# Optimization experiments

Measured on AMD Instinct MI355X. Metric: run time of the kernel, lower is better.

Reference implementation:

```python
"""Hybrid decoder block: parallel head groups (Hymba-style) of FoX forgetting attention and xLSTM mLSTM,
then a SwiGLU FFN, then a Gemma-3n-style gated per-layer input embedding.

Inputs:  x (BATCH, SEQ, D_MODEL) float32, p (DEPTH, BATCH, SEQ, PLE_DIM) float32, per-layer weights stacked on a leading DEPTH axis.
Output:  (BATCH, SEQ, D_MODEL).
"""
import jax, jax.numpy as jnp
from jax import lax
import numpy as np

D_MODEL = 2048
BATCH = 4
SEQ = 4096
DEPTH = 1

PLE_DIM = 256
ATTN_HEADS = 8
ATTN_HEAD_DIM = 128
ATTN_BLOCK = 128
MLSTM_HEADS = 4
MLSTM_QK_DIM = 128
MLSTM_V_DIM = 256
MLSTM_CHUNK = 64
CONV_WIDTH = 4
ATTN_WIDTH = ATTN_HEADS * ATTN_HEAD_DIM
MLSTM_QK_WIDTH = MLSTM_HEADS * MLSTM_QK_DIM
MLSTM_WIDTH = MLSTM_HEADS * MLSTM_V_DIM
MIX_WIDTH = ATTN_WIDTH + MLSTM_WIDTH
D_FF = -(-8 * D_MODEL // (3 * 256)) * 256
IN_WIDTHS = (ATTN_WIDTH, ATTN_WIDTH, ATTN_WIDTH, ATTN_HEADS,
             MLSTM_QK_WIDTH, MLSTM_QK_WIDTH, MLSTM_WIDTH, MLSTM_HEADS, MLSTM_HEADS, MLSTM_WIDTH)
IN_COLS = sum(IN_WIDTHS)
EPS = 1e-6


def rms_norm(u, w):
    uf = u.astype(jnp.float32)
    y = uf * lax.rsqrt(jnp.mean(uf * uf, axis=-1, keepdims=True) + EPS)
    return y.astype(u.dtype) * w


def causal_dwconv(u, w, b):
    K, C = w.shape
    out = lax.conv_general_dilated(u, w[:, None, :], window_strides=(1,), padding=[(K - 1, 0)],
                                   dimension_numbers=('NWC', 'WIO', 'NWC'), feature_group_count=C)
    return out + b


def forgetting_attention(q, k, v, logf):
    B, S, H, d = q.shape
    q = q.transpose(0, 2, 1, 3)
    k = k.transpose(0, 2, 1, 3)
    v = v.transpose(0, 2, 1, 3)
    c = jnp.cumsum(logf, axis=1).transpose(0, 2, 1)
    kpos = jnp.arange(S)
    scale = d ** -0.5

    def block(bi):
        start = bi * ATTN_BLOCK
        qb = lax.dynamic_slice_in_dim(q, start, ATTN_BLOCK, axis=2)
        cb = lax.dynamic_slice_in_dim(c, start, ATTN_BLOCK, axis=2)
        s = jnp.einsum('bhqd,bhkd->bhqk', qb, k).astype(jnp.float32) * scale
        s = s + cb[..., :, None] - c[..., None, :]
        qpos = start + jnp.arange(ATTN_BLOCK)
        s = jnp.where(kpos[None, :] <= qpos[:, None], s, -jnp.inf)
        pr = jax.nn.softmax(s, axis=-1).astype(v.dtype)
        return jnp.einsum('bhqk,bhkd->bhqd', pr, v)

    o = lax.map(block, jnp.arange(S // ATTN_BLOCK))
    return o.transpose(1, 0, 3, 2, 4).reshape(B, S, H * d)


def mlstm_chunkwise(q, k, v, i_pre, logf):
    B, H, S, dk = q.shape
    dv = v.shape[-1]
    L = MLSTM_CHUNK
    NC = S // L
    qc = jnp.moveaxis(q.reshape(B, H, NC, L, dk), 2, 0)
    kc = jnp.moveaxis(k.reshape(B, H, NC, L, dk), 2, 0)
    vc = jnp.moveaxis(v.reshape(B, H, NC, L, dv), 2, 0)
    ic = jnp.moveaxis(i_pre.reshape(B, H, NC, L), 2, 0)
    fc = jnp.moveaxis(logf.reshape(B, H, NC, L), 2, 0)
    causal = jnp.tril(jnp.ones((L, L), dtype=bool))

    def step(carry, xs):
        C, n, m = carry
        qt, kt, vt, it, ft = xs
        b = jnp.cumsum(ft, axis=-1)
        D = b[..., :, None] - b[..., None, :] + it[..., None, :]
        D = jnp.where(causal, D, -jnp.inf)
        inter = b + m[..., None]
        m_t = jnp.maximum(inter, jnp.max(D, axis=-1))
        w_intra = jnp.exp(D - m_t[..., None])
        w_inter = jnp.exp(inter - m_t)
        s_qk = jnp.einsum('bhtd,bhsd->bhts', qt, kt) * w_intra
        num = jnp.einsum('bhts,bhsv->bhtv', s_qk, vt) + w_inter[..., None] * jnp.einsum('bhvd,bhtd->bhtv', C, qt)
        den = jnp.sum(s_qk, axis=-1) + w_inter * jnp.einsum('bhd,bhtd->bht', n, qt)
        h = num / jnp.maximum(jnp.abs(den), jnp.exp(-m_t))[..., None]
        bL = b[..., -1]
        g = bL[..., None] - b + it
        m_new = jnp.maximum(bL + m, jnp.max(g, axis=-1))
        ws = jnp.exp(g - m_new[..., None])
        wc = jnp.exp(bL + m - m_new)
        C_new = wc[..., None, None] * C + jnp.einsum('bhs,bhsv,bhsd->bhvd', ws, vt, kt)
        n_new = wc[..., None] * n + jnp.einsum('bhs,bhsd->bhd', ws, kt)
        return (C_new, n_new, m_new), h

    init = (jnp.zeros((B, H, dv, dk), jnp.float32), jnp.zeros((B, H, dk), jnp.float32), jnp.zeros((B, H), jnp.float32))
    _, hs = lax.scan(step, init, (qc, kc, vc, ic, fc))
    return jnp.moveaxis(hs, 0, 2).reshape(B, H, S, dv)


def setup_inputs(seed: int = 0) -> dict:
    key = jax.random.key(seed)
    ks = jax.random.split(key, 24)
    f32 = jnp.float32

    def nrm(k, shape, scale):
        return jax.random.normal(k, shape, f32) * scale

    def gain(k, shape):
        return 1.0 + 0.01 * jax.random.normal(k, shape, f32)

    return {
        'x': nrm(ks[0], (BATCH, SEQ, D_MODEL), 1.0),
        'p': nrm(ks[1], (DEPTH, BATCH, SEQ, PLE_DIM), 1.0),
        'w_norm_mix': gain(ks[2], (DEPTH, D_MODEL)),
        'w_in': nrm(ks[3], (DEPTH, D_MODEL, IN_COLS), D_MODEL ** -0.5),
        'fox_f_bias': jnp.linspace(1.0, 5.0, ATTN_HEADS, dtype=f32)[None, :] + nrm(ks[4], (DEPTH, ATTN_HEADS), 0.1),
        'q_norm_w': gain(ks[5], (DEPTH, ATTN_HEAD_DIM)),
        'k_norm_w': gain(ks[6], (DEPTH, ATTN_HEAD_DIM)),
        'mlstm_conv_w': nrm(ks[7], (DEPTH, CONV_WIDTH, 2 * MLSTM_QK_WIDTH), CONV_WIDTH ** -0.5),
        'mlstm_conv_b': nrm(ks[8], (DEPTH, 2 * MLSTM_QK_WIDTH), 0.01),
        'mlstm_i_bias': nrm(ks[9], (DEPTH, MLSTM_HEADS), 0.1),
        'mlstm_f_bias': jnp.linspace(3.0, 6.0, MLSTM_HEADS, dtype=f32)[None, :] + nrm(ks[10], (DEPTH, MLSTM_HEADS), 0.1),
        'mlstm_out_norm_w': gain(ks[11], (DEPTH, MLSTM_WIDTH)),
        'w_out': nrm(ks[12], (DEPTH, MIX_WIDTH, D_MODEL), MIX_WIDTH ** -0.5),
        'w_norm_ffn': gain(ks[13], (DEPTH, D_MODEL)),
        'w_ffn_gate': nrm(ks[14], (DEPTH, D_MODEL, D_FF), D_MODEL ** -0.5),
        'w_ffn_up': nrm(ks[15], (DEPTH, D_MODEL, D_FF), D_MODEL ** -0.5),
        'w_ffn_down': nrm(ks[16], (DEPTH, D_FF, D_MODEL), D_FF ** -0.5),
        'w_norm_ple': gain(ks[17], (DEPTH, D_MODEL)),
        'w_ple_gate': nrm(ks[18], (DEPTH, D_MODEL, D_MODEL), D_MODEL ** -0.5),
        'w_ple_proj': nrm(ks[19], (DEPTH, PLE_DIM, D_MODEL), PLE_DIM ** -0.5),
        'w_ple_post_norm': gain(ks[20], (DEPTH, D_MODEL)),
    }


def reference(x, p, w_norm_mix, w_in, fox_f_bias, q_norm_w, k_norm_w, mlstm_conv_w, mlstm_conv_b,
              mlstm_i_bias, mlstm_f_bias, mlstm_out_norm_w, w_out, w_norm_ffn, w_ffn_gate, w_ffn_up,
              w_ffn_down, w_norm_ple, w_ple_gate, w_ple_proj, w_ple_post_norm):
    B, S, _ = x.shape
    f32 = jnp.float32
    split_points = np.cumsum(IN_WIDTHS)[:-1].tolist()
    for i in range(DEPTH):
        h = rms_norm(x, w_norm_mix[i])
        proj = h @ w_in[i]
        aq, ak, av, af, mq, mk, mv, mi, mf, mo = jnp.split(proj, split_points, axis=-1)

        aq = rms_norm(aq.reshape(B, S, ATTN_HEADS, ATTN_HEAD_DIM), q_norm_w[i])
        ak = rms_norm(ak.reshape(B, S, ATTN_HEADS, ATTN_HEAD_DIM), k_norm_w[i])
        av = av.reshape(B, S, ATTN_HEADS, ATTN_HEAD_DIM)
        a_logf = jax.nn.log_sigmoid(af.astype(f32) + fox_f_bias[i].astype(f32))
        attn_out = forgetting_attention(aq, ak, av, a_logf)

        mqk = jax.nn.silu(causal_dwconv(jnp.concatenate([mq, mk], axis=-1), mlstm_conv_w[i], mlstm_conv_b[i]))
        mq, mk = jnp.split(mqk, 2, axis=-1)
        mq = mq.reshape(B, S, MLSTM_HEADS, MLSTM_QK_DIM).transpose(0, 2, 1, 3).astype(f32) * (MLSTM_QK_DIM ** -0.5)
        mk = mk.reshape(B, S, MLSTM_HEADS, MLSTM_QK_DIM).transpose(0, 2, 1, 3).astype(f32)
        mv = mv.reshape(B, S, MLSTM_HEADS, MLSTM_V_DIM).transpose(0, 2, 1, 3).astype(f32)
        m_i = (mi.astype(f32) + mlstm_i_bias[i].astype(f32)).transpose(0, 2, 1)
        m_logf = jax.nn.log_sigmoid(mf.astype(f32) + mlstm_f_bias[i].astype(f32)).transpose(0, 2, 1)
        ht = mlstm_chunkwise(mq, mk, mv, m_i, m_logf)
        ht = rms_norm(ht.transpose(0, 2, 1, 3), jnp.ones((), f32)).reshape(B, S, MLSTM_WIDTH)
        mlstm_out = (ht.astype(x.dtype) * mlstm_out_norm_w[i]) * jax.nn.sigmoid(mo)

        x = x + jnp.concatenate([attn_out, mlstm_out], axis=-1) @ w_out[i]

        h2 = rms_norm(x, w_norm_ffn[i])
        x = x + (jax.nn.silu(h2 @ w_ffn_gate[i]) * (h2 @ w_ffn_up[i])) @ w_ffn_down[i]

        gate = jax.nn.sigmoid(rms_norm(x, w_norm_ple[i]) @ w_ple_gate[i])
        e = rms_norm(p[i] @ w_ple_proj[i], w_ple_post_norm[i])
        x = x + gate * e
    return x
```

## Files before the change

### kernel.hip

```cpp
#include <hip/hip_runtime.h>
#include <hip/hip_cooperative_groups.h>
#include <hip/hip_bf16.h>
#include <cstdio>
#include <cstdint>
namespace cg = cooperative_groups;

constexpr int NB = 4, SEQ = 4096, DM = 2048, MROWS = NB * SEQ;
constexpr int PLE = 256, AH = 8, MH = 4, DFF = 5632, INC = 6160;
constexpr int PROJ_LD = 6144, NIN = 6400;
constexpr int PC_AQ = 0, PC_AK = 1024, PC_AV = 2048, PC_MQ = 3072, PC_MK = 3584, PC_MV = 4096, PC_MO = 5120;
constexpr float EPS = 1e-6f;
constexpr float LOG2E = 1.4426950408889634f;

typedef unsigned short bf16_t;
typedef float f32x4 __attribute__((ext_vector_type(4)));
typedef float f32x2 __attribute__((ext_vector_type(2)));
typedef unsigned u32x4 __attribute__((ext_vector_type(4)));
typedef unsigned u32x2 __attribute__((ext_vector_type(2)));
typedef __bf16 bf16x2_t __attribute__((ext_vector_type(2)));
__device__ __forceinline__ unsigned cvtpk2(float lo, float hi) { f32x2 v = {lo, hi}; bf16x2_t b = __builtin_convertvector(v, bf16x2_t); return __builtin_bit_cast(unsigned, b); }
__device__ __forceinline__ float bflo(unsigned w) { return __uint_as_float(w << 16); }
__device__ __forceinline__ float bfhi(unsigned w) { return __uint_as_float(w & 0xffff0000u); }
__device__ __forceinline__ float sigmoidf_(float x) { return __builtin_amdgcn_rcpf(1.f + __expf(-x)); }
namespace pg8 {
// ... 404 lines not shown
#define STEP(t, BUF, LASTCHK) do {                                                                                               \
        float ar = 0.f; if constexpr (MODE == 1) ar = cur.aux[AUX_AREF + (t)];                                                    \
        const bool last_ = LASTCHK && ((t) + 1 >= NT);                                                                            \
        if (last_) { SLOAD_H(nxt, MODE, 0); } else { SLOAD_H(cur, MODE, KBASE((t) + 1)); }                                         \
        SBAR(); qkt<BUF, MODE>(p0, p1, K_lds, ckl, r32, hi, S.qr); SBAR();                                                          \
        if (last_) { _Pragma("unroll") for (int d0 = 0; d0 < 8; ++d0) S.qr[d0] = load8(nxt.Q + (size_t)(nxt.P0 + wid * QBLK) * Pitch<MODE>::qp + (unsigned)(r32 * Pitch<MODE>::qp + d0 * 16 + hi * 8)); SBAR(); } \
        { const int kb_ = KBASE(t); if (kb_ + KVBLK - 1 > qlo) mask_tile<MODE>(p0, p1, qm - kb_); }                               \
        if constexpr (MODE == 0) { partialSM(p0, p1, m_reg, mn, al); RESC(al); finishSM(p0, p1, al, l_reg, pa0, pa1, pa2, pa3); }    \
        else { linScale(p0, p1, __builtin_amdgcn_exp2f(ar - m2row)); linFinish(p0, p1, l_reg, pa0, pa1, pa2, pa3); }               \
        SBAR(); pv_tile<BUF>(o, vb0, pa0, pa1, pa2, pa3); SBAR();                                                                 \
        VMW(); SWRITE_H((BUF) ^ 1);                                                                                               \
        __syncthreads(); } while (0)
    for (int t = 0; t < NT; t += 2) { STEP(t, 0, false); STEP(t + 1, 1, true); }
    { float lv = l_reg; if constexpr (MODE == 1) lv = fmaxf(fabsf(l_reg), cur.aux[AUX_MEXP + qlo + r32]);
      if (hi == 0) li_l[r32] = lv; }
    asm volatile("s_waitcnt lgkmcnt(0)" ::: "memory");
    float rli[16];
#pragma unroll
    for (int r = 0; r < 16; ++r) rli[r] = __builtin_amdgcn_rcpf(li_l[crow(r, hi)]);
    bf16* Ow = cur.O + (size_t)(qlo) * Pitch<MODE>::op;
#pragma unroll
    for (int r = 0; r < 16; ++r) { const int orow = crow(r, hi);
#pragma unroll
        for (int d0 = 0; d0 < 4; ++d0) { const float v = o[d0][r] * rli[r];
            const float vn = __shfl_xor(v, 1);
            if ((r32 & 1) == 0) *(unsigned*)(Ow + (unsigned)(orow * Pitch<MODE>::op + d0 * 32 + r32)) = cvtpk(v, vn); } }
    asm volatile("s_waitcnt lgkmcnt(0)" ::: "memory");
#undef RESC
#undef KBASE
#undef STEP
}
#define TRRD2(dst, base, off) asm volatile("ds_read_b64_tr_b16 %0, %1 offset:%2" : "=&v"(dst) : "v"(base), "i"(off) : "memory")
#define FRAG8(l, h) (bf16x8){l[0], l[1], l[2], l[3], h[0], h[1], h[2], h[3]}
struct StateRef { const bf16* K; const bf16* V; bf16* U; float* nU; float scale; int P0; };
__device__ __forceinline__ void mlstm_state_block(const StateRef& R, char* lds) {
    int tid0_ = threadIdx.x; asm volatile("" : "+v"(tid0_));
    const int tid = tid0_, wid = __builtin_amdgcn_readfirstlane(tid >> 6), lane = tid & 63, r32 = lane & 31, hi = lane >> 5;
    const int sr = tid >> 4, sc = (tid & 15) * 8, vst0 = v_st(sr, sc), vst1 = v_st(32 + sr, sc);
    bf16x8 sva0, sva1, svb0, svb1, sk0, sk1;
#define MS_LOAD(t) do { const bf16* vp_ = R.V + (size_t)(R.P0 + (t) * 64) * 6144; const bf16* kp_ = R.K + (size_t)(R.P0 + (t) * 64) * 512;                 \
        sva0 = load8(vp_ + (unsigned)(sr * 6144 + sc)); sva1 = load8(vp_ + (unsigned)((32 + sr) * 6144 + sc));                                          \
        svb0 = load8(vp_ + (unsigned)(sr * 6144 + 128 + sc)); svb1 = load8(vp_ + (unsigned)((32 + sr) * 6144 + 128 + sc));                              \
        sk0 = load8(kp_ + (unsigned)(sr * 512 + sc)); sk1 = load8(kp_ + (unsigned)((32 + sr) * 512 + sc)); } while (0)
#define MS_WRITE(b) do { char* B_ = lds + (b) * 49152; *(bf16x8*)(B_ + vst0) = sva0; *(bf16x8*)(B_ + vst1) = sva1; *(bf16x8*)(B_ + 16384 + vst0) = svb0;           \
        *(bf16x8*)(B_ + 16384 + vst1) = svb1; *(bf16x8*)(B_ + 32768 + vst0) = sk0; *(bf16x8*)(B_ + 32768 + vst1) = sk1; } while (0)
    f32x16 acc[4] = {}; f32x16 accn = {};
    const int half = wid >> 2, d0 = wid & 3;
    const int rb = (int)(uintptr_t)lds + v_rd_base(lane);
    const int vbw = rb + half * 16384 + d0 * 512, kbw = rb + 32768, knw = kbw + (wid & 3) * 512;
    const bf16x8 ones = {0x3F80, 0x3F80, 0x3F80, 0x3F80, 0x3F80, 0x3F80, 0x3F80, 0x3F80};
#define MS_KSTEP(BUF, ks) do { s16x4 bl, bh, al0, ah0, al1, ah1, al2, ah2, al3, ah3, nl, nh;                                                             \
        TRRD2(bl, vbw, (BUF) * 49152 + (ks) * 4096); TRRD2(bh, vbw, (BUF) * 49152 + (ks) * 4096 + 2048);                                                  \
        TRRD2(al0, kbw, (BUF) * 49152 + 0 * 512 + (ks) * 4096); TRRD2(ah0, kbw, (BUF) * 49152 + 0 * 512 + (ks) * 4096 + 2048);                            \
        TRRD2(al1, kbw, (BUF) * 49152 + 1 * 512 + (ks) * 4096); TRRD2(ah1, kbw, (BUF) * 49152 + 1 * 512 + (ks) * 4096 + 2048);                            \
        TRRD2(al2, kbw, (BUF) * 49152 + 2 * 512 + (ks) * 4096); TRRD2(ah2, kbw, (BUF) * 49152 + 2 * 512 + (ks) * 4096 + 2048);                            \
        TRRD2(al3, kbw, (BUF) * 49152 + 3 * 512 + (ks) * 4096); TRRD2(ah3, kbw, (BUF) * 49152 + 3 * 512 + (ks) * 4096 + 2048);                            \
        TRRD2(nl, knw, (BUF) * 49152 + (ks) * 4096); TRRD2(nh, knw, (BUF) * 49152 + (ks) * 4096 + 2048);                                                  \
        asm volatile("s_waitcnt lgkmcnt(0)" ::: "memory"); SBAR();                                                                                        \
        const bf16x8 bfr = FRAG8(bl, bh);                                                                                                                 \
        acc[0] = __builtin_amdgcn_mfma_f32_32x32x16_bf16(FRAG8(al0, ah0), bfr, acc[0], 0, 0, 0);                                                          \
        acc[1] = __builtin_amdgcn_mfma_f32_32x32x16_bf16(FRAG8(al1, ah1), bfr, acc[1], 0, 0, 0);                                                          \
        acc[2] = __builtin_amdgcn_mfma_f32_32x32x16_bf16(FRAG8(al2, ah2), bfr, acc[2], 0, 0, 0);                                                          \
        acc[3] = __builtin_amdgcn_mfma_f32_32x32x16_bf16(FRAG8(al3, ah3), bfr, acc[3], 0, 0, 0);                                                          \
        accn = __builtin_amdgcn_mfma_f32_32x32x16_bf16(FRAG8(nl, nh), ones, accn, 0, 0, 0); SBAR(); } while (0)
#define MS_TILE(t, BUF) do { if ((t) + 1 < 4) MS_LOAD((t) + 1); SBAR();                                                                                   \
        MS_KSTEP(BUF, 0); MS_KSTEP(BUF, 1); MS_KSTEP(BUF, 2); MS_KSTEP(BUF, 3);                                                                            \
        if ((t) + 1 < 4) { VMW(); MS_WRITE((BUF) ^ 1); } __syncthreads(); } while (0)
    MS_LOAD(0); VMW(); MS_WRITE(0); __syncthreads();
    MS_TILE(0, 0); MS_TILE(1, 1); MS_TILE(2, 0); MS_TILE(3, 1);
#pragma unroll
    for (int e0 = 0; e0 < 4; ++e0)
#pragma unroll
        for (int r = 0; r < 16; ++r) { const float v = acc[e0][r] * R.scale, vn = __shfl_xor(v, 1);
            if ((r32 & 1) == 0) *(unsigned*)(R.U + (unsigned)((32 * e0 + crow(r, hi)) * 256 + 128 * half + 32 * d0 + r32)) = cvtpk(v, vn); }
    if (wid < 4 && r32 == 0) {
#pragma unroll
        for (int r = 0; r < 16; ++r) R.nU[32 * wid + crow(r, hi)] = accn[r] * R.scale; }
#undef MS_LOAD
#undef MS_WRITE
#undef MS_KSTEP
#undef MS_TILE
}
__device__ __forceinline__ bf16x8 scale8(bf16x8 v, float w) {
    const u32x4 u = __builtin_bit_cast(u32x4, v); u32x4 r;
    r.x = cvtpk(::bflo(u.x) * w, ::bfhi(u.x) * w); r.y = cvtpk(::bflo(u.y) * w, ::bfhi(u.y) * w); r.z = cvtpk(::bflo(u.z) * w, ::bfhi(u.z) * w); r.w = cvtpk(::bflo(u.w) * w, ::bfhi(u.w) * w);
    return __builtin_bit_cast(bf16x8, r);
}
struct OutRef { const bf16* Q; const bf16* K; const bf16* V; const bf16* C; const float* nC; bf16* O; const float* aux; float aref, mprev; int P0; };
__device__ __forceinline__ void mlstm_out_pass(const OutRef& R, char* lds) {
    int tid0_ = threadIdx.x; asm volatile("" : "+v"(tid0_));
    const int tid = tid0_, wid = __builtin_amdgcn_readfirstlane(tid >> 6), lane = tid & 63, r32 = lane & 31, hi = lane >> 5;
    const int qlo = R.P0 + wid * QBLK, qm = qlo + r32 - 4 * hi;
    char* V_lds = lds; char* K_lds = lds + 2 * SHM_V;
    float* ws = (float*)(lds + OFF_WS) + wid * 64; float* li_l = ws; const float* ckl = nullptr;
    const int sr = tid >> 4, sc = (tid & 15) * 8, vst0 = v_st(sr, sc), vst1 = v_st(32 + sr, sc), kws = KSWZ(sr, sc * 2);
    const int vb0 = (int)(uintptr_t)V_lds + v_rd_base(lane);
    bf16x8 qr[8], st_v0, st_v1, st_k0, st_k1;
#pragma unroll
    for (int d0 = 0; d0 < 8; ++d0) qr[d0] = load8(R.Q + (size_t)qlo * 512 + (unsigned)(r32 * 512 + d0 * 16 + hi * 8));
    const float m2row = R.aux[qlo + r32];
    const float fr = __builtin_amdgcn_exp2f(R.aref - m2row), wst = __builtin_amdgcn_exp2f(R.mprev - m2row);
    float l_reg = 0.f; f32x16 o[4] = {}; f32x16 p0, p1; bf16x8 pa0, pa1, pa2, pa3;
#define MO_LOADKV(t) do { const bf16* vp_ = R.V + (size_t)(R.P0 + (t) * 64) * 6144; const bf16* kp_ = R.K + (size_t)(R.P0 + (t) * 64) * 512;               \
        st_v0 = load8(vp_ + (unsigned)(sr * 6144 + sc)); st_v1 = load8(vp_ + (unsigned)((32 + sr) * 6144 + sc));                                        \
        st_k0 = load8(kp_ + (unsigned)(sr * 512 + sc)); st_k1 = load8(kp_ + (unsigned)((32 + sr) * 512 + sc)); } while (0)
#define MO_LOADC(j) do { const bf16* cp_ = R.C + (size_t)((j) * 64) * 256; st_v0 = load8(cp_ + (unsigned)(sr * 256 + sc)); st_v1 = load8(cp_ + (unsigned)((32 + sr) * 256 + sc)); } while (0)
#define MO_WRITEV(b) do { *(bf16x8*)(V_lds + (b) * SHM_V + vst0) = st_v0; *(bf16x8*)(V_lds + (b) * SHM_V + vst1) = st_v1; } while (0)
#define MO_WRITEK(b) do { *(bf16x8*)(K_lds + (b) * SHM_K + kws) = st_k0; *(bf16x8*)(K_lds + (b) * SHM_K + kws + 32 * 256) = st_k1; } while (0)
    MO_LOADKV(0); VMW(); MO_WRITEV(0); MO_WRITEK(0); __syncthreads();
#define MO_STEP(i, BUF) do {                                                                                                                             \
        if ((i) + 1 < 4) MO_LOADKV((i) + 1); else if ((i) + 1 < 6) MO_LOADC((i) + 1 - 4);                                                                 \
        SBAR();                                                                                                                                         \
        if ((i) < 4) { qkt<BUF, 1>(p0, p1, K_lds, ckl, r32, hi, qr); SBAR();                                                                              \
            { const int kb_ = R.P0 + (i) * 64; if (kb_ + KVBLK - 1 > qlo) mask_tile<1>(p0, p1, qm - kb_); }                                                \
            linScale(p0, p1, fr); linFinish(p0, p1, l_reg, pa0, pa1, pa2, pa3); }                                                                         \
        else { pa0 = scale8(qr[4 * ((i) - 4) + 0], wst); pa1 = scale8(qr[4 * ((i) - 4) + 1], wst); pa2 = scale8(qr[4 * ((i) - 4) + 2], wst); pa3 = scale8(qr[4 * ((i) - 4) + 3], wst); } \
        SBAR(); pv_tile<BUF>(o, vb0, pa0, pa1, pa2, pa3); SBAR();                                                                                        \
        if ((i) + 1 < 6) { VMW(); MO_WRITEV((BUF) ^ 1); if ((i) + 1 < 4) MO_WRITEK((BUF) ^ 1); }                                                          \
        __syncthreads(); } while (0)
    MO_STEP(0, 0); MO_STEP(1, 1); MO_STEP(2, 0); MO_STEP(3, 1); MO_STEP(4, 0); MO_STEP(5, 1);
    { float qn = 0.f;
#pragma unroll
      for (int d0 = 0; d0 < 8; ++d0) { const u32x4 u = __builtin_bit_cast(u32x4, qr[d0]); const f32x4 na = *(const f32x4*)(R.nC + d0 * 16 + hi * 8), nb = *(const f32x4*)(R.nC + d0 * 16 + hi * 8 + 4);
          qn += ::bflo(u.x) * na[0] + ::bfhi(u.x) * na[1] + ::bflo(u.y) * na[2] + ::bfhi(u.y) * na[3] + ::bflo(u.z) * nb[0] + ::bfhi(u.z) * nb[1] + ::bflo(u.w) * nb[2] + ::bfhi(u.w) * nb[3]; }
      auto rr = __builtin_amdgcn_permlane32_swap(__float_as_uint(qn), __float_as_uint(qn), false, false);
      l_reg += wst * (__uint_as_float(rr[0]) + __uint_as_float(rr[1])); }
    { const float lv = fmaxf(fabsf(l_reg), R.aux[AUX_MEXP + qlo + r32]); if (hi == 0) li_l[r32] = lv; }
    asm volatile("s_waitcnt lgkmcnt(0)" ::: "memory");
    float rli[16];
#pragma unroll
    for (int r = 0; r < 16; ++r) rli[r] = __builtin_amdgcn_rcpf(li_l[crow(r, hi)]);
    bf16* Ow = R.O + (size_t)qlo * 1024;
#pragma unroll
    for (int r = 0; r < 16; ++r) { const int orow = crow(r, hi);
#pragma unroll
        for (int d0 = 0; d0 < 4; ++d0) { const float v = o[d0][r] * rli[r]; const float vn = __shfl_xor(v, 1);
            if ((r32 & 1) == 0) *(unsigned*)(Ow + (unsigned)(orow * 1024 + d0 * 32 + r32)) = cvtpk(v, vn); } }
    asm volatile("s_waitcnt lgkmcnt(0)" ::: "memory");
    __syncthreads();
#undef MO_LOADKV
#undef MO_LOADC
// ... 237 lines not shown
    for (int w = 0; w < wid; ++w) base += red[w];
    if (fox) {
        float* CK = (float*)(A.ws + WS_CK) + (size_t)(b * AH + h) * SEQ + 8 * tid;
#pragma unroll
        for (int i = 0; i < 8; ++i) CK[i] = -(base + lf[i]) * 11.313708498984761f;
    } else {
        const float ib = A.mi_bias[h];
        float a[8], lm[8]; float rm = -__builtin_inff();
#pragma unroll
        for (int i = 0; i < 8; ++i) { a[i] = (Gp[i * 16 + 8 + h] + ib) - (base + lf[i]); rm = fmaxf(rm, a[i]); lm[i] = rm; }
        float im = rm;
#pragma unroll
        for (int o = 1; o < 64; o <<= 1) { const float t = __shfl_up(im, o); if (lane >= o) im = fmaxf(im, t); }
        if (lane == 63) red[8 + wid] = im;
        __syncthreads();
        float ex = __shfl_up(im, 1); if (lane == 0) ex = -__builtin_inff();
        for (int w = 0; w < wid; ++w) ex = fmaxf(ex, red[8 + w]);
        const size_t o0 = (size_t)(b * MH + h) * SEQ + 8 * tid;
        float* A2 = (float*)(A.ws + WS_A2) + o0; float* M2 = (float*)(A.ws + WS_M2) + o0; float* ME = (float*)(A.ws + WS_MEXP) + o0;
#pragma unroll
        for (int i = 0; i < 8; ++i) { const float Mt = fmaxf(0.f, fmaxf(ex, lm[i])); A2[i] = a[i] * LOG2E; M2[i] = Mt * LOG2E; ME[i] = expf(-((base + lf[i]) + Mt)); }
        float tm = rm; tm = fmaxf(tm, __shfl_xor(tm, 1)); tm = fmaxf(tm, __shfl_xor(tm, 2)); tm = fmaxf(tm, __shfl_xor(tm, 4)); tm = fmaxf(tm, __shfl_xor(tm, 8)); tm = fmaxf(tm, __shfl_xor(tm, 16));
        if ((lane & 31) == 0) ((float*)(A.ws + WS_AREF))[(b * MH + h) * SEQ + (tid >> 5)] = tm * LOG2E;
    }
}
__device__ __forceinline__ void unpack8(const u32x4 w, float (&f)[8]) { f[0] = bflo(w.x); f[1] = bfhi(w.x); f[2] = bflo(w.y); f[3] = bfhi(w.y); f[4] = bflo(w.z); f[5] = bfhi(w.z); f[6] = bflo(w.w); f[7] = bfhi(w.w); }
__device__ __forceinline__ u32x4 pack8f(const float (&f)[8]) { u32x4 w; w.x = cvtpk2(f[0], f[1]); w.y = cvtpk2(f[2], f[3]); w.z = cvtpk2(f[4], f[5]); w.w = cvtpk2(f[6], f[7]); return w; }
__device__ __forceinline__ void qk_norm_rows(const Args& A, int gw, int NGW, int lane) {
    bf16_t* PROJ = (bf16_t*)(A.ws + WS_R1);
    const int d0 = (8 * lane) & 127;
    float qw[8], kw[8];
#pragma unroll
    for (int i = 0; i < 8; ++i) { qw[i] = A.q_norm_w[d0 + i]; kw[i] = A.k_norm_w[d0 + i]; }
    for (int m = gw; m < MROWS; m += NGW) {
        bf16_t* p = PROJ + (size_t)m * PROJ_LD + 8 * lane;
        u32x4 raw[4];
#pragma unroll
        for (int j = 0; j < 4; ++j) raw[j] = *(const u32x4*)(p + 512 * j);
#pragma unroll
        for (int j = 0; j < 4; ++j) { float f[8]; unpack8(raw[j], f); float s = 0.f;
#pragma unroll
            for (int i = 0; i < 8; ++i) s += f[i] * f[i];
            s += __shfl_xor(s, 1); s += __shfl_xor(s, 2); s += __shfl_xor(s, 4); s += __shfl_xor(s, 8);
            const float rs = 1.f / sqrtf(s * (1.f / 128.f) + EPS);
#pragma unroll
            for (int i = 0; i < 8; ++i) f[i] = f[i] * rs * (j < 2 ? qw[i] : kw[i]);
            *(u32x4*)(p + 512 * j) = pack8f(f); }
    }
}
template <int KPART> __device__ __forceinline__ void mconv_rows(const Args& A, int gw, int NGW, int lane) {
    const bf16_t* PROJ = (const bf16_t*)(A.ws + WS_R1) + (KPART ? PC_MK : PC_MQ) + 8 * lane;
    bf16_t* OUT = (bf16_t*)(A.ws + (KPART ? WS_MK : WS_MQ)) + 8 * lane;
    const int c0 = KPART * 512 + 8 * lane, hh = lane >> 4;
    float w[4][8], bb[8];
#pragma unroll
    for (int j = 0; j < 4; ++j)
#pragma unroll
        for (int i = 0; i < 8; ++i) w[j][i] = A.conv_w[j * 1024 + c0 + i];
#pragma unroll
    for (int i = 0; i < 8; ++i) bb[i] = A.conv_b[c0 + i];
    for (int m = gw; m < MROWS; m += NGW) {
        const int t = m & (SEQ - 1), b = m / SEQ;
        float acc[8];
#pragma unroll
        for (int i = 0; i < 8; ++i) acc[i] = bb[i];
#pragma unroll
        for (int j = 0; j < 4; ++j) { if (t - 3 + j >= 0) { float f[8]; unpack8(*(const u32x4*)(PROJ + (size_t)(m - 3 + j) * PROJ_LD), f);
#pragma unroll
                for (int i = 0; i < 8; ++i) acc[i] = fmaf(w[j][i], f[i], acc[i]); } }
        float sc;
        if (KPART) { const int bh = b * MH + hh; sc = exp2f(((const float*)(A.ws + WS_A2))[(size_t)bh * SEQ + t] - ((const float*)(A.ws + WS_AREF))[bh * SEQ + (t >> 8)]); }
        else sc = 0.08838834764831845f;
#pragma unroll
        for (int i = 0; i < 8; ++i) acc[i] = acc[i] * sigmoidf_(acc[i]) * sc;
        *(u32x4*)(OUT + (size_t)m * 512) = pack8f(acc);
    }
}
__device__ __forceinline__ void mlstm_out_rows(const Args& A, int gw, int NGW, int lane) {
    const bf16_t* HB = (const bf16_t*)(A.ws + WS_HB) + 16 * lane;
    const bf16_t* MO = (const bf16_t*)(A.ws + WS_R1) + PC_MO + 16 * lane;
    bf16_t* MIX = (bf16_t*)(A.ws + WS_R2) + 1024 + 16 * lane;
    float ow[16];
#pragma unroll
    for (int i = 0; i < 16; ++i) ow[i] = A.out_norm_w[16 * lane + i];
    for (int m = gw; m < MROWS; m += NGW) {
        float h[16], g[16];
        { float f[8]; unpack8(*(const u32x4*)(HB + (size_t)m * 1024), f);
#pragma unroll
          for (int i = 0; i < 8; ++i) h[i] = f[i];
          unpack8(*(const u32x4*)(HB + (size_t)m * 1024 + 8), f);
#pragma unroll
          for (int i = 0; i < 8; ++i) h[8 + i] = f[i];
          unpack8(*(const u32x4*)(MO + (size_t)m * PROJ_LD), f);
#pragma unroll
          for (int i = 0; i < 8; ++i) g[i] = f[i];
          unpack8(*(const u32x4*)(MO + (size_t)m * PROJ_LD + 8), f);
#pragma unroll
          for (int i = 0; i < 8; ++i) g[8 + i] = f[i]; }
        float s = 0.f;
#pragma unroll
        for (int i = 0; i < 16; ++i) s += h[i] * h[i];
        s += __shfl_xor(s, 1); s += __shfl_xor(s, 2); s += __shfl_xor(s, 4); s += __shfl_xor(s, 8);
        const float rs = 1.f / sqrtf(s * (1.f / 256.f) + EPS);
        float o[8];
#pragma unroll
        for (int i = 0; i < 8; ++i) o[i] = h[i] * rs * ow[i] * sigmoidf_(g[i]);
        *(u32x4*)(MIX + (size_t)m * DM) = pack8f(o);
#pragma unroll
        for (int i = 0; i < 8; ++i) o[i] = h[8 + i] * rs * ow[8 + i] * sigmoidf_(g[8 + i]);
// ... 40 lines not shown
    r.Q = PROJ + PC_AQ; r.K = PROJ + PC_AK; r.V = PROJ + PC_AV; r.O = (fa::bf16*)(A.ws + WS_R2) + row0 * DM + h * 128;
    r.aux = (const float*)(A.ws + WS_CK) + (size_t)bh * SEQ; r.P0 = (i == 0 ? (x & 7) : 15 - (x & 7)) * 256; return r;
}

#ifndef ONLY
#define ONLY -1
#endif
#ifndef REP0
#define REP0 1
#endif
#ifndef REP1
#define REP1 1
#endif
#ifndef REP3
#define REP3 1
#endif
#ifndef REP6
#define REP6 1
#endif
#ifndef REP2B
#define REP2B 1
#endif
#ifndef REP4
#define REP4 1
#endif
#ifndef XSYNC
#define XSYNC 0
#endif
#ifndef REP5
#define REP5 1
#endif
#ifndef REP2A
#define REP2A 1
#endif
#ifndef SKIPMASK
#define SKIPMASK 0
#endif
#define PH(k) if constexpr (ONLY < 0 ? !((SKIPMASK >> (k)) & 1) : ONLY == (k))
template <class T> __device__ __forceinline__ T* as_global(T* p) { return (T*)(__attribute__((address_space(1))) T*)p; }
__device__ __forceinline__ Args load_args() {
#if defined(__HIP_DEVICE_COMPILE__)
    const __attribute__((address_space(4))) Args* ap = (const __attribute__((address_space(4))) Args*)__builtin_amdgcn_kernarg_segment_ptr();
    asm volatile("" : "+s"(ap));
    Args a = *ap;
#define FX(f) a.f = as_global(a.f)
    FX(x); FX(p); FX(w_norm_mix); FX(w_in); FX(fox_f_bias); FX(q_norm_w); FX(k_norm_w); FX(conv_w); FX(conv_b); FX(mi_bias); FX(mf_bias); FX(out_norm_w); FX(w_out); FX(w_norm_ffn);
    FX(w_gate); FX(w_up); FX(w_down); FX(w_norm_ple); FX(w_ple_gate); FX(w_ple_proj); FX(w_ple_post); FX(out); FX(ws);
#undef FX
    return a;
#else
    return Args{};
#endif
}
#define ARGS() load_args()
__global__ void __launch_bounds__(NTHREADS, 2) fwd_megakernel(Args Aunused) {
    extern __shared__ __attribute__((aligned(16))) unsigned char lds[];
    cg::grid_group grid = cg::this_grid();
    LAS unsigned char* ldsl = (LAS unsigned char*)lds;
    const int G = gridDim.x, bx = blockIdx.x, NGW = G * NWAVES;
#define LANEVARS() int tid_ = threadIdx.x; asm volatile("" : "+v"(tid_)); const int lane = tid_ & 63, wave = __builtin_amdgcn_readfirstlane(tid_ >> 6), gw = bx * NWAVES + wave; (void)lane; (void)gw

    if (threadIdx.x < 16) ((volatile LAS unsigned*)(ldsl + 131072))[threadIdx.x] = 0u;
    { unsigned* bw = (unsigned*)(ARGS().ws + WS_BAR); if (bx == 0) for (int i = threadIdx.x; i < 4096 + 16 * 64; i += NTHREADS) bw[i] = 0u; }
    __syncthreads();
    PH(0) for (int rep = 0; rep < REP0; ++rep) { const Args A = ARGS(); LANEVARS(); p0_prologue(A, ldsl, gw, NGW, lane, wave); }
    grid.sync();
    XcdBarrier xbar = xcd_barrier_post((unsigned*)(ARGS().ws + WS_BAR), (volatile LAS unsigned*)(ldsl + 131072));
#define GRID_BAR() xcd_barrier(xbar)
    for (int rep = 0; rep < XSYNC; ++rep) GRID_BAR();
    PH(1) { const Args A = ARGS(); gate_cols(A, ldsl, bx, G); }
    PH(1) for (int rep = 0; rep < REP1; ++rep) { const Args A = ARGS(); unsigned char* ws = A.ws;
        pg8::Gemm g{(const bf16_t*)(ws + WS_R2), (const bf16_t*)(ws + WS_WIN), MROWS, PROJ_LD, DM}; pg8::StaticOrder S; S.init(MROWS, PROJ_LD, G, bx);
        pg8::EpiProj E{(bf16_t*)(ws + WS_R1), (const float*)(ws + WS_SS) + 3 * MROWS};
        pg8::gemm_phase<pg8::EpiProj, pg8::StaticOrder, true, true>(ldsl, g, S, E);
    }
    PH(10) { const Args A = ARGS(); unsigned char* ws = A.ws; float* SS = (float*)(ws + WS_SS);
        pg8::Gemm g{(const bf16_t*)(ws + WS_R3), (const bf16_t*)(ws + WS_WPP), MROWS, DM, PLE}; pg8::StaticOrder S; S.init(MROWS, DM, G, bx);
        pg8::EpiE E{(bf16_t*)(ws + WS_ERAW), SS};
        pg8::gemm_phase<pg8::EpiE, pg8::StaticOrder, true, true>(ldsl, g, S, E);
    }
    GRID_BAR();
    PH(2) for (int rep = 0; rep < REP2A; ++rep) { const Args A = ARGS(); for (int v = bx; v < NB * AH + NB * MH; v += G) { scan_sequence(A, v, (LAS float*)ldsl); __syncthreads(); } }
    PH(2) { const Args A = ARGS(); LANEVARS(); qk_norm_rows(A, gw, NGW, lane); }
    PH(2) for (int rep = 0; rep < REP2A; ++rep) { const Args A = ARGS(); LANEVARS(); mconv_rows<0>(A, gw, NGW, lane); }
    GRID_BAR();
    PH(2) for (int rep = 0; rep < REP2B; ++rep) { const Args A = ARGS(); LANEVARS(); mconv_rows<1>(A, gw, NGW, lane); }
    GRID_BAR();
    PH(3) for (int rep = 0; rep < REP3; ++rep) { const Args A = ARGS(); const int w = bx & 255, x = w & 15, g = w >> 4;
        unsigned char* ws = A.ws; unsigned* gcnt = (unsigned*)(ws + WS_GB) + 64 * g;
        const int b = g / MH, h = g % MH; const size_t row0 = (size_t)b * SEQ;
        const float* M2 = (const float*)(ws + WS_M2) + (size_t)g * SEQ; const float aref = ((const float*)(ws + WS_AREF))[g * SEQ + x];
        const fa::bf16* MQp = (const fa::bf16*)(ws + WS_MQ) + row0 * 512 + h * 128; const fa::bf16* MKp = (const fa::bf16*)(ws + WS_MK) + row0 * 512 + h * 128;
        const fa::bf16* MVp = (const fa::bf16*)(ws + WS_R1) + row0 * PROJ_LD + PC_MV + h * 256;
        { fa::StateRef R{MKp, MVp, (fa::bf16*)(ws + WS_UB) + (size_t)(g * 16 + x) * 32768, (float*)(ws + WS_NU) + (g * 16 + x) * 128, exp2f(aref - M2[256 * x + 255]), 256 * x};
          fa::mlstm_state_block(R, (char*)lds); }
        group_barrier(gcnt, 16u * (2 * rep + 1));
        mlstm_scan(A, g, x);
        group_barrier(gcnt, 16u * (2 * rep + 2));
#pragma nounroll
        for (int half = 0; half < 2; ++half) {
            fa::OutRef R{MQp, MKp, MVp + half * 128, (const fa::bf16*)(ws + WS_CB) + (size_t)(g * 16 + x) * 32768 + half * 128, (const float*)(ws + WS_NC) + (g * 16 + x) * 128,
                         (fa::bf16*)(ws + WS_HB) + row0 * 1024 + h * 256 + half * 128, M2, aref, x > 0 ? M2[256 * x - 1] : 0.f, 256 * x};
            fa::mlstm_out_pass(R, (char*)lds); }
        fa::Seam S;
        { fa::BlockRef c = p3_fblock(A, w, 0); fa::attn_prime<0>(c, (char*)lds, S);
#pragma nounroll
          for (int i = 0; i < 2; ++i) { const fa::BlockRef n = p3_fblock(A, w, 1); fa::attn_block<0>(c, n, (char*)lds, S); c = n; } }
        asm volatile("s_waitcnt vmcnt(0)" ::: "memory");
        __syncthreads();
    }
    GRID_BAR();
    PH(4) for (int rep = 0; rep < REP4; ++rep) { const Args A = ARGS(); LANEVARS(); mlstm_out_rows(A, gw, NGW, lane); }
    GRID_BAR();
    PH(5) for (int rep = 0; rep < REP5; ++rep) { const Args A = ARGS(); unsigned char* ws = A.ws; float* SS = (float*)(ws + WS_SS);
        pg8::Gemm g{(const bf16_t*)(ws + WS_R2), (const bf16_t*)(ws + WS_WO), MROWS, DM, DM}; pg8::StaticOrder S; S.init(MROWS, DM, G, bx);
        pg8::EpiRes<false> E{A.x, (bf16_t*)(ws + WS_R3), SS + MROWS, rep == 0};
        pg8::gemm_phase<pg8::EpiRes<false>, pg8::StaticOrder, true, true>(ldsl, g, S, E);
    }
    GRID_BAR();
    PH(6) for (int rep = 0; rep < REP6; ++rep) { const Args A = ARGS(); unsigned char* ws = A.ws; float* SS = (float*)(ws + WS_SS);
        pg8::Gemm g{(const bf16_t*)(ws + WS_R3), (const bf16_t*)(ws + WS_WGU), MROWS, 2 * DFF, DM}; pg8::StaticOrder S; S.init(MROWS, 2 * DFF, G, bx);
        pg8::EpiSwiGLU E{(bf16_t*)(ws + WS_R1), SS + MROWS};
        pg8::gemm_phase<pg8::EpiSwiGLU, pg8::StaticOrder, true, true>(ldsl, g, S, E);
    }
    GRID_BAR();
    PH(7) { const Args A = ARGS(); unsigned char* ws = A.ws; float* SS = (float*)(ws + WS_SS);
        pg8::Gemm g{(const bf16_t*)(ws + WS_R1), (const bf16_t*)(ws + WS_WD), MROWS, DM, DFF}; pg8::StaticOrder S; S.init(MROWS, DM, G, bx);
        pg8::EpiRes<true> E{(const void*)(ws + WS_R3), (bf16_t*)(ws + WS_R2), SS + 2 * MROWS, 1};
        pg8::gemm_phase<pg8::EpiRes<true>, pg8::StaticOrder, true, true>(ldsl, g, S, E);
    }
    GRID_BAR();
    PH(8) { const Args A = ARGS(); unsigned char* ws = A.ws; float* SS = (float*)(ws + WS_SS);
        pg8::Gemm g{(const bf16_t*)(ws + WS_R2), (const bf16_t*)(ws + WS_WPG), MROWS, DM, DM}; pg8::StaticOrder S; S.init(MROWS, DM, G, bx);
        pg8::EpiFinal E{A.out, (const bf16_t*)(ws + WS_R2), (const bf16_t*)(ws + WS_ERAW), A.w_ple_post, SS + 2 * MROWS, SS};
        pg8::gemm_phase<pg8::EpiFinal, pg8::StaticOrder, true, true>(ldsl, g, S, E);
    }
}

extern "C" void kernel_launch(void* const* d_in, const int* in_sizes, int n_in, void* d_out, int out_size, void* d_ws, size_t ws_size, hipStream_t stream) {
    static int grid = 0;
    if (grid == 0) {
        if (n_in != 21 || in_sizes[0] != MROWS * DM || out_size != MROWS * DM || ws_size < WS_END) {
            fprintf(stderr, "kernel_launch: unexpected shapes (n_in %d, in0 %d, out %d, ws %zu; need ws >= %zu)\n", n_in, n_in > 0 ? in_sizes[0] : -1, out_size, ws_size, (size_t)WS_END); grid = -1; return; }
        int dev = 0, cus = 0, per_cu = 0;
        (void)hipGetDevice(&dev); (void)hipDeviceGetAttribute(&cus, hipDeviceAttributeMultiprocessorCount, dev);
        if (hipFuncSetAttribute((const void*)fwd_megakernel, hipFuncAttributeMaxDynamicSharedMemorySize, LDS_BYTES) != hipSuccess) { fprintf(stderr, "kernel_launch: hipFuncSetAttribute failed\n"); grid = -1; return; }
        if (hipOccupancyMaxActiveBlocksPerMultiprocessor(&per_cu, (const void*)fwd_megakernel, NTHREADS, LDS_BYTES) != hipSuccess || per_cu < 1) { fprintf(stderr, "kernel_launch: occupancy query says %d blocks per CU\n", per_cu); per_cu = 1; }
        (void)hipGetLastError();
        if (per_cu > 1) per_cu = 1;
        grid = cus * per_cu;
        if (grid != 256) { fprintf(stderr, "kernel_launch: this kernel is laid out for a 256-CU device (got %d workgroups)\n", grid); grid = -1; return; }
    }
    if (grid < 0) return;
    Args a{};
    a.x = (const float*)d_in[0]; a.p = (const float*)d_in[1]; a.w_norm_mix = (const float*)d_in[2]; a.w_in = (const float*)d_in[3]; a.fox_f_bias = (const float*)d_in[4];
    a.q_norm_w = (const float*)d_in[5]; a.k_norm_w = (const float*)d_in[6]; a.conv_w = (const float*)d_in[7]; a.conv_b = (const float*)d_in[8]; a.mi_bias = (const float*)d_in[9];
    a.mf_bias = (const float*)d_in[10]; a.out_norm_w = (const float*)d_in[11]; a.w_out = (const float*)d_in[12]; a.w_norm_ffn = (const float*)d_in[13]; a.w_gate = (const float*)d_in[14];
    a.w_up = (const float*)d_in[15]; a.w_down = (const float*)d_in[16]; a.w_norm_ple = (const float*)d_in[17]; a.w_ple_gate = (const float*)d_in[18]; a.w_ple_proj = (const float*)d_in[19];
    a.w_ple_post = (const float*)d_in[20];
    a.out = (float*)d_out; a.ws = (unsigned char*)d_ws;
    void* args[] = {&a};
    hipError_t e = hipLaunchCooperativeKernel((const void*)fwd_megakernel, dim3(grid), dim3(NTHREADS), args, LDS_BYTES, stream);
    if (e != hipSuccess) fprintf(stderr, "kernel_launch: cooperative launch failed: %s (grid %d)\n", hipGetErrorString(e), grid);
}
```

Before: 2.023 ms.

## Fuse mLSTM q/k conv passes and apply key decay scaling at LDS write

The mLSTM q and k causal-conv passes become one pass, with each lane covering 16 channels across both parts. The per-position exp2 decay scale on k is removed from the conv and applied instead when k tiles are written to LDS in the state and output passes, using the a2 array. This removes one grid-wide barrier and one sweep over the projection buffer. The qk-norm and conv loops now prefetch the next row's data, and REP7/REP8 benchmarking repeat loops are added. In exchange, scale8 work is recomputed in every block that reads k, and extra loads of a2 are added.

```diff
diff --git a/kernel.hip b/kernel.hip
--- a/kernel.hip
+++ b/kernel.hip
@@ -460,17 +460,23 @@
 }
 #define TRRD2(dst, base, off) asm volatile("ds_read_b64_tr_b16 %0, %1 offset:%2" : "=&v"(dst) : "v"(base), "i"(off) : "memory")
 #define FRAG8(l, h) (bf16x8){l[0], l[1], l[2], l[3], h[0], h[1], h[2], h[3]}
-struct StateRef { const bf16* K; const bf16* V; bf16* U; float* nU; float scale; int P0; };
+__device__ __forceinline__ bf16x8 scale8(bf16x8 v, float w) {
+    const u32x4 u = __builtin_bit_cast(u32x4, v); u32x4 r;
+    r.x = cvtpk(::bflo(u.x) * w, ::bfhi(u.x) * w); r.y = cvtpk(::bflo(u.y) * w, ::bfhi(u.y) * w); r.z = cvtpk(::bflo(u.z) * w, ::bfhi(u.z) * w); r.w = cvtpk(::bflo(u.w) * w, ::bfhi(u.w) * w);
+    return __builtin_bit_cast(bf16x8, r);
+}
+struct StateRef { const bf16* K; const bf16* V; bf16* U; float* nU; const float* a2; float aref, scale; int P0; };
 __device__ __forceinline__ void mlstm_state_block(const StateRef& R, char* lds) {
     int tid0_ = threadIdx.x; asm volatile("" : "+v"(tid0_));
     const int tid = tid0_, wid = __builtin_amdgcn_readfirstlane(tid >> 6), lane = tid & 63, r32 = lane & 31, hi = lane >> 5;
     const int sr = tid >> 4, sc = (tid & 15) * 8, vst0 = v_st(sr, sc), vst1 = v_st(32 + sr, sc);
-    bf16x8 sva0, sva1, svb0, svb1, sk0, sk1;
+    bf16x8 sva0, sva1, svb0, svb1, sk0, sk1; float sf0, sf1;
 #define MS_LOAD(t) do { const bf16* vp_ = R.V + (size_t)(R.P0 + (t) * 64) * 6144; const bf16* kp_ = R.K + (size_t)(R.P0 + (t) * 64) * 512;                 \
         sva0 = load8(vp_ + (unsigned)(sr * 6144 + sc)); sva1 = load8(vp_ + (unsigned)((32 + sr) * 6144 + sc));                                          \
         svb0 = load8(vp_ + (unsigned)(sr * 6144 + 128 + sc)); svb1 = load8(vp_ + (unsigned)((32 + sr) * 6144 + 128 + sc));                              \
-        sk0 = load8(kp_ + (unsigned)(sr * 512 + sc)); sk1 = load8(kp_ + (unsigned)((32 + sr) * 512 + sc)); } while (0)
-#define MS_WRITE(b) do { char* B_ = lds + (b) * 49152; *(bf16x8*)(B_ + vst0) = sva0; *(bf16x8*)(B_ + vst1) = sva1; *(bf16x8*)(B_ + 16384 + vst0) = svb0;           \
+        sk0 = load8(kp_ + (unsigned)(sr * 512 + sc)); sk1 = load8(kp_ + (unsigned)((32 + sr) * 512 + sc));                                              \
+        sf0 = R.a2[R.P0 + (t) * 64 + sr]; sf1 = R.a2[R.P0 + (t) * 64 + 32 + sr]; } while (0)
+#define MS_WRITE(b) do { char* B_ = lds + (b) * 49152; sk0 = scale8(sk0, __builtin_amdgcn_exp2f(sf0 - R.aref)); sk1 = scale8(sk1, __builtin_amdgcn_exp2f(sf1 - R.aref)); *(bf16x8*)(B_ + vst0) = sva0; *(bf16x8*)(B_ + vst1) = sva1; *(bf16x8*)(B_ + 16384 + vst0) = svb0;           \
         *(bf16x8*)(B_ + 16384 + vst1) = svb1; *(bf16x8*)(B_ + 32768 + vst0) = sk0; *(bf16x8*)(B_ + 32768 + vst1) = sk1; } while (0)
     f32x16 acc[4] = {}; f32x16 accn = {};
     const int half = wid >> 2, d0 = wid & 3;
@@ -509,12 +515,7 @@
 #undef MS_KSTEP
 #undef MS_TILE
 }
-__device__ __forceinline__ bf16x8 scale8(bf16x8 v, float w) {
-    const u32x4 u = __builtin_bit_cast(u32x4, v); u32x4 r;
-    r.x = cvtpk(::bflo(u.x) * w, ::bfhi(u.x) * w); r.y = cvtpk(::bflo(u.y) * w, ::bfhi(u.y) * w); r.z = cvtpk(::bflo(u.z) * w, ::bfhi(u.z) * w); r.w = cvtpk(::bflo(u.w) * w, ::bfhi(u.w) * w);
-    return __builtin_bit_cast(bf16x8, r);
-}
-struct OutRef { const bf16* Q; const bf16* K; const bf16* V; const bf16* C; const float* nC; bf16* O; const float* aux; float aref, mprev; int P0; };
+struct OutRef { const bf16* Q; const bf16* K; const bf16* V; const bf16* C; const float* nC; bf16* O; const float* aux; const float* a2; float aref, mprev; int P0; };
 __device__ __forceinline__ void mlstm_out_pass(const OutRef& R, char* lds) {
     int tid0_ = threadIdx.x; asm volatile("" : "+v"(tid0_));
     const int tid = tid0_, wid = __builtin_amdgcn_readfirstlane(tid >> 6), lane = tid & 63, r32 = lane & 31, hi = lane >> 5;
@@ -523,7 +524,7 @@
     float* ws = (float*)(lds + OFF_WS) + wid * 64; float* li_l = ws; const float* ckl = nullptr;
     const int sr = tid >> 4, sc = (tid & 15) * 8, vst0 = v_st(sr, sc), vst1 = v_st(32 + sr, sc), kws = KSWZ(sr, sc * 2);
     const int vb0 = (int)(uintptr_t)V_lds + v_rd_base(lane);
-    bf16x8 qr[8], st_v0, st_v1, st_k0, st_k1;
+    bf16x8 qr[8], st_v0, st_v1, st_k0, st_k1; float sf0 = 0.f, sf1 = 0.f;
 #pragma unroll
     for (int d0 = 0; d0 < 8; ++d0) qr[d0] = load8(R.Q + (size_t)qlo * 512 + (unsigned)(r32 * 512 + d0 * 16 + hi * 8));
     const float m2row = R.aux[qlo + r32];
@@ -531,10 +532,11 @@
     float l_reg = 0.f; f32x16 o[4] = {}; f32x16 p0, p1; bf16x8 pa0, pa1, pa2, pa3;
 #define MO_LOADKV(t) do { const bf16* vp_ = R.V + (size_t)(R.P0 + (t) * 64) * 6144; const bf16* kp_ = R.K + (size_t)(R.P0 + (t) * 64) * 512;               \
         st_v0 = load8(vp_ + (unsigned)(sr * 6144 + sc)); st_v1 = load8(vp_ + (unsigned)((32 + sr) * 6144 + sc));                                        \
-        st_k0 = load8(kp_ + (unsigned)(sr * 512 + sc)); st_k1 = load8(kp_ + (unsigned)((32 + sr) * 512 + sc)); } while (0)
+        st_k0 = load8(kp_ + (unsigned)(sr * 512 + sc)); st_k1 = load8(kp_ + (unsigned)((32 + sr) * 512 + sc));                                          \
+        sf0 = R.a2[R.P0 + (t) * 64 + sr]; sf1 = R.a2[R.P0 + (t) * 64 + 32 + sr]; } while (0)
 #define MO_LOADC(j) do { const bf16* cp_ = R.C + (size_t)((j) * 64) * 256; st_v0 = load8(cp_ + (unsigned)(sr * 256 + sc)); st_v1 = load8(cp_ + (unsigned)((32 + sr) * 256 + sc)); } while (0)
 #define MO_WRITEV(b) do { *(bf16x8*)(V_lds + (b) * SHM_V + vst0) = st_v0; *(bf16x8*)(V_lds + (b) * SHM_V + vst1) = st_v1; } while (0)
-#define MO_WRITEK(b) do { *(bf16x8*)(K_lds + (b) * SHM_K + kws) = st_k0; *(bf16x8*)(K_lds + (b) * SHM_K + kws + 32 * 256) = st_k1; } while (0)
+#define MO_WRITEK(b) do { *(bf16x8*)(K_lds + (b) * SHM_K + kws) = scale8(st_k0, __builtin_amdgcn_exp2f(sf0 - R.aref)); *(bf16x8*)(K_lds + (b) * SHM_K + kws + 32 * 256) = scale8(st_k1, __builtin_amdgcn_exp2f(sf1 - R.aref)); } while (0)
     MO_LOADKV(0); VMW(); MO_WRITEV(0); MO_WRITEK(0); __syncthreads();
 #define MO_STEP(i, BUF) do {                                                                                                                             \
         if ((i) + 1 < 4) MO_LOADKV((i) + 1); else if ((i) + 1 < 6) MO_LOADC((i) + 1 - 4);                                                                 \
@@ -838,11 +840,15 @@
     float qw[8], kw[8];
 #pragma unroll
     for (int i = 0; i < 8; ++i) { qw[i] = A.q_norm_w[d0 + i]; kw[i] = A.k_norm_w[d0 + i]; }
+    u32x4 raw[4];
+#pragma unroll
+    for (int j = 0; j < 4; ++j) raw[j] = *(const u32x4*)(PROJ + (size_t)gw * PROJ_LD + 8 * lane + 512 * j);
     for (int m = gw; m < MROWS; m += NGW) {
-        bf16_t* p = PROJ + (size_t)m * PROJ_LD + 8 * lane;
-        u32x4 raw[4];
-#pragma unroll
-        for (int j = 0; j < 4; ++j) raw[j] = *(const u32x4*)(p + 512 * j);
+        bf16_t* p = PROJ + (size_t)m * PROJ_LD + 8 * lane; const bool more = m + NGW < MROWS;
+        u32x4 nraw[4];
+        if (more) {
+#pragma unroll
+            for (int j = 0; j < 4; ++j) nraw[j] = *(const u32x4*)(p + (size_t)NGW * PROJ_LD + 512 * j); }
 #pragma unroll
         for (int j = 0; j < 4; ++j) { float f[8]; unpack8(raw[j], f); float s = 0.f;
 #pragma unroll
@@ -852,35 +858,53 @@
 #pragma unroll
             for (int i = 0; i < 8; ++i) f[i] = f[i] * rs * (j < 2 ? qw[i] : kw[i]);
             *(u32x4*)(p + 512 * j) = pack8f(f); }
-    }
-}
-template <int KPART> __device__ __forceinline__ void mconv_rows(const Args& A, int gw, int NGW, int lane) {
-    const bf16_t* PROJ = (const bf16_t*)(A.ws + WS_R1) + (KPART ? PC_MK : PC_MQ) + 8 * lane;
-    bf16_t* OUT = (bf16_t*)(A.ws + (KPART ? WS_MK : WS_MQ)) + 8 * lane;
-    const int c0 = KPART * 512 + 8 * lane, hh = lane >> 4;
-    float w[4][8], bb[8];
+        if (more) {
+#pragma unroll
+            for (int j = 0; j < 4; ++j) raw[j] = nraw[j]; }
+    }
+}
+__device__ __forceinline__ void mconv_rows(const Args& A, int gw, int NGW, int lane) {
+    const bf16_t* PROJ = (const bf16_t*)(A.ws + WS_R1) + PC_MQ + 16 * lane;
+    bf16_t* OUT = (bf16_t*)(A.ws + (lane < 32 ? WS_MQ : WS_MK)) + 16 * (lane & 31);
+    const int c0 = 16 * lane;
+    float w[4][16], bb[16];
 #pragma unroll
     for (int j = 0; j < 4; ++j)
 #pragma unroll
-        for (int i = 0; i < 8; ++i) w[j][i] = A.conv_w[j * 1024 + c0 + i];
-#pragma unroll
-    for (int i = 0; i < 8; ++i) bb[i] = A.conv_b[c0 + i];
+        for (int i = 0; i < 16; ++i) w[j][i] = A.conv_w[j * 1024 + c0 + i];
+#pragma unroll
+    for (int i = 0; i < 16; ++i) bb[i] = A.conv_b[c0 + i];
+    const float sc = lane < 32 ? 0.08838834764831845f : 1.f;
+    u32x4 tap[4][2];
+#define MC_LOAD(dst, m_) do { const int t_ = (m_) & (SEQ - 1); _Pragma("unroll") for (int j = 0; j < 4; ++j) { \
+        if (t_ - 3 + j >= 0) { (dst)[j][0] = *(const u32x4*)(PROJ + (size_t)((m_) - 3 + j) * PROJ_LD); (dst)[j][1] = *(const u32x4*)(PROJ + (size_t)((m_) - 3 + j) * PROJ_LD + 8); } \
+        else { (dst)[j][0] = (u32x4){0u, 0u, 0u, 0u}; (dst)[j][1] = (u32x4){0u, 0u, 0u, 0u}; } } } while (0)
+    MC_LOAD(tap, gw);
     for (int m = gw; m < MROWS; m += NGW) {
-        const int t = m & (SEQ - 1), b = m / SEQ;
-        float acc[8];
-#pragma unroll
-        for (int i = 0; i < 8; ++i) acc[i] = bb[i];
-#pragma unroll
-        for (int j = 0; j < 4; ++j) { if (t - 3 + j >= 0) { float f[8]; unpack8(*(const u32x4*)(PROJ + (size_t)(m - 3 + j) * PROJ_LD), f);
-#pragma unroll
-                for (int i = 0; i < 8; ++i) acc[i] = fmaf(w[j][i], f[i], acc[i]); } }
-        float sc;
-        if (KPART) { const int bh = b * MH + hh; sc = exp2f(((const float*)(A.ws + WS_A2))[(size_t)bh * SEQ + t] - ((const float*)(A.ws + WS_AREF))[bh * SEQ + (t >> 8)]); }
-        else sc = 0.08838834764831845f;
-#pragma unroll
-        for (int i = 0; i < 8; ++i) acc[i] = acc[i] * sigmoidf_(acc[i]) * sc;
-        *(u32x4*)(OUT + (size_t)m * 512) = pack8f(acc);
-    }
+        const bool more = m + NGW < MROWS; u32x4 ntap[4][2];
+        if (more) MC_LOAD(ntap, m + NGW);
+        float acc[16];
+#pragma unroll
+        for (int i = 0; i < 16; ++i) acc[i] = bb[i];
+#pragma unroll
+        for (int j = 0; j < 4; ++j) { float f[8]; unpack8(tap[j][0], f);
+#pragma unroll
+            for (int i = 0; i < 8; ++i) acc[i] = fmaf(w[j][i], f[i], acc[i]);
+            unpack8(tap[j][1], f);
+#pragma unroll
+            for (int i = 0; i < 8; ++i) acc[8 + i] = fmaf(w[j][8 + i], f[i], acc[8 + i]); }
+        float o[8];
+#pragma unroll
+        for (int i = 0; i < 8; ++i) o[i] = acc[i] * sigmoidf_(acc[i]) * sc;
+        *(u32x4*)(OUT + (size_t)m * 512) = pack8f(o);
+#pragma unroll
+        for (int i = 0; i < 8; ++i) o[i] = acc[8 + i] * sigmoidf_(acc[8 + i]) * sc;
+        *(u32x4*)(OUT + (size_t)m * 512 + 8) = pack8f(o);
+        if (more) {
+#pragma unroll
+            for (int j = 0; j < 4; ++j) { tap[j][0] = ntap[j][0]; tap[j][1] = ntap[j][1]; } }
+    }
+#undef MC_LOAD
 }
 __device__ __forceinline__ void mlstm_out_rows(const Args& A, int gw, int NGW, int lane) {
     const bf16_t* HB = (const bf16_t*)(A.ws + WS_HB) + 16 * lane;
@@ -987,6 +1011,12 @@
 #endif
 #ifndef REP2A
 #define REP2A 1
+#endif
+#ifndef REP7
+#define REP7 1
+#endif
+#ifndef REP8
+#define REP8 1
 #endif
 #ifndef SKIPMASK
 #define SKIPMASK 0
@@ -1037,9 +1067,7 @@
     GRID_BAR();
     PH(2) for (int rep = 0; rep < REP2A; ++rep) { const Args A = ARGS(); for (int v = bx; v < NB * AH + NB * MH; v += G) { scan_sequence(A, v, (LAS float*)ldsl); __syncthreads(); } }
     PH(2) { const Args A = ARGS(); LANEVARS(); qk_norm_rows(A, gw, NGW, lane); }
-    PH(2) for (int rep = 0; rep < REP2A; ++rep) { const Args A = ARGS(); LANEVARS(); mconv_rows<0>(A, gw, NGW, lane); }
-    GRID_BAR();
-    PH(2) for (int rep = 0; rep < REP2B; ++rep) { const Args A = ARGS(); LANEVARS(); mconv_rows<1>(A, gw, NGW, lane); }
+    PH(2) for (int rep = 0; rep < REP2A; ++rep) { const Args A = ARGS(); LANEVARS(); mconv_rows(A, gw, NGW, lane); }
     GRID_BAR();
     PH(3) for (int rep = 0; rep < REP3; ++rep) { const Args A = ARGS(); const int w = bx & 255, x = w & 15, g = w >> 4;
         unsigned char* ws = A.ws; unsigned* gcnt = (unsigned*)(ws + WS_GB) + 64 * g;
@@ -1047,7 +1075,7 @@
         const float* M2 = (const float*)(ws + WS_M2) + (size_t)g * SEQ; const float aref = ((const float*)(ws + WS_AREF))[g * SEQ + x];
         const fa::bf16* MQp = (const fa::bf16*)(ws + WS_MQ) + row0 * 512 + h * 128; const fa::bf16* MKp = (const fa::bf16*)(ws + WS_MK) + row0 * 512 + h * 128;
         const fa::bf16* MVp = (const fa::bf16*)(ws + WS_R1) + row0 * PROJ_LD + PC_MV + h * 256;
-        { fa::StateRef R{MKp, MVp, (fa::bf16*)(ws + WS_UB) + (size_t)(g * 16 + x) * 32768, (float*)(ws + WS_NU) + (g * 16 + x) * 128, exp2f(aref - M2[256 * x + 255]), 256 * x};
+        { fa::StateRef R{MKp, MVp, (fa::bf16*)(ws + WS_UB) + (size_t)(g * 16 + x) * 32768, (float*)(ws + WS_NU) + (g * 16 + x) * 128, (const float*)(ws + WS_A2) + (size_t)g * SEQ, aref, exp2f(aref - M2[256 * x + 255]), 256 * x};
           fa::mlstm_state_block(R, (char*)lds); }
         group_barrier(gcnt, 16u * (2 * rep + 1));
         mlstm_scan(A, g, x);
@@ -1055,7 +1083,7 @@
 #pragma nounroll
         for (int half = 0; half < 2; ++half) {
             fa::OutRef R{MQp, MKp, MVp + half * 128, (const fa::bf16*)(ws + WS_CB) + (size_t)(g * 16 + x) * 32768 + half * 128, (const float*)(ws + WS_NC) + (g * 16 + x) * 128,
-                         (fa::bf16*)(ws + WS_HB) + row0 * 1024 + h * 256 + half * 128, M2, aref, x > 0 ? M2[256 * x - 1] : 0.f, 256 * x};
+                         (fa::bf16*)(ws + WS_HB) + row0 * 1024 + h * 256 + half * 128, M2, (const float*)(ws + WS_A2) + (size_t)g * SEQ, aref, x > 0 ? M2[256 * x - 1] : 0.f, 256 * x};
             fa::mlstm_out_pass(R, (char*)lds); }
         fa::Seam S;
         { fa::BlockRef c = p3_fblock(A, w, 0); fa::attn_prime<0>(c, (char*)lds, S);
@@ -1079,13 +1107,13 @@
         pg8::gemm_phase<pg8::EpiSwiGLU, pg8::StaticOrder, true, true>(ldsl, g, S, E);
     }
     GRID_BAR();
-    PH(7) { const Args A = ARGS(); unsigned char* ws = A.ws; float* SS = (float*)(ws + WS_SS);
+    PH(7) for (int rep = 0; rep < REP7; ++rep) { const Args A = ARGS(); unsigned char* ws = A.ws; float* SS = (float*)(ws + WS_SS) + (rep + 1 < REP7 ? 2 * MROWS : 0);
         pg8::Gemm g{(const bf16_t*)(ws + WS_R1), (const bf16_t*)(ws + WS_WD), MROWS, DM, DFF}; pg8::StaticOrder S; S.init(MROWS, DM, G, bx);
         pg8::EpiRes<true> E{(const void*)(ws + WS_R3), (bf16_t*)(ws + WS_R2), SS + 2 * MROWS, 1};
         pg8::gemm_phase<pg8::EpiRes<true>, pg8::StaticOrder, true, true>(ldsl, g, S, E);
     }
     GRID_BAR();
-    PH(8) { const Args A = ARGS(); unsigned char* ws = A.ws; float* SS = (float*)(ws + WS_SS);
+    PH(8) for (int rep = 0; rep < REP8; ++rep) { const Args A = ARGS(); unsigned char* ws = A.ws; float* SS = (float*)(ws + WS_SS);
         pg8::Gemm g{(const bf16_t*)(ws + WS_R2), (const bf16_t*)(ws + WS_WPG), MROWS, DM, DM}; pg8::StaticOrder S; S.init(MROWS, DM, G, bx);
         pg8::EpiFinal E{A.out, (const bf16_t*)(ws + WS_R2), (const bf16_t*)(ws + WS_ERAW), A.w_ple_post, SS + 2 * MROWS, SS};
         pg8::gemm_phase<pg8::EpiFinal, pg8::StaticOrder, true, true>(ldsl, g, S, E);
```

Result: no change. 1.995 ms (-1.4%).
